# Optimization experiments

Hardware: AMD Instinct MI355X
Metric: run time of the kernel (lower is better)

Reference implementation:

```python
import jax, jax.numpy as jnp
from jax import lax
import numpy as np

D_MODEL = 1024
BATCH = 8
SEQ = 2048
DEPTH = 1

MIX_WIDTH = D_MODEL
HG_WIDTH = MIX_WIDTH // 2
HG_HEAD_DIM = 128
HG_HEADS = HG_WIDTH // HG_HEAD_DIM
GL_WIDTH = MIX_WIDTH - HG_WIDTH
GL_HEADS = 4
GL_DV = GL_WIDTH // GL_HEADS
GL_DK = GL_DV // 2
GL_QK = GL_HEADS * GL_DK
GATE_RANK = 16
GATE_TAU = 16.0
CHUNK = 16
N_GROUPS = 8
EXPERTS_PER_GROUP = 8
N_EXPERTS = N_GROUPS * EXPERTS_PER_GROUP
TOP_K = 2
D_EXPERT = D_MODEL // 2
MOE_BLOCK = 128
DEEPNORM_ALPHA = (2.0 * DEPTH) ** 0.25
DEEPNORM_BETA = (8.0 * DEPTH) ** -0.25
LN_EPS = 1e-5
IN_SPLITS = (HG_WIDTH, HG_WIDTH, HG_WIDTH, HG_WIDTH, GL_QK, GL_QK, GL_WIDTH, GATE_RANK, GL_WIDTH)
IN_COLS = sum(IN_SPLITS)


def layer_norm(x, g, b):
    xf = x.astype(jnp.float32)
    mu = jnp.mean(xf, -1, keepdims=True)
    var = jnp.mean(jnp.square(xf - mu), -1, keepdims=True)
    return ((xf - mu) * lax.rsqrt(var + LN_EPS) * g.astype(jnp.float32) + b.astype(jnp.float32)).astype(x.dtype)


def head_rms_norm(o, gain):
    B, T, H, dv = o.shape
    o = o * lax.rsqrt(jnp.mean(jnp.square(o), -1, keepdims=True) + LN_EPS)
    return o.reshape(B, T, H * dv) * gain.astype(jnp.float32)


def to_chunks(t):
    B, T, H, d = t.shape
    return t.reshape(B, T // CHUNK, CHUNK, H, d).transpose(0, 3, 1, 2, 4)


def chunk_gla(q, k, v, log_g):
    B, T, H, dk = q.shape
    dv = v.shape[-1]
    q, k, v, lg = [to_chunks(t.astype(jnp.float32)) for t in (q, k, v, log_g)]
    b = jnp.cumsum(lg, axis=3)
    b_last = b[..., -1:, :]
    causal = jnp.tril(jnp.ones((CHUNK, CHUNK), bool))[:, :, None]
    diff = b[..., :, None, :] - b[..., None, :, :]
    decay = jnp.exp(jnp.where(causal, diff, -jnp.inf))
    scores = jnp.einsum('bhntsk,bhnsk->bhnts', q[..., :, None, :] * decay, k)
    o_intra = jnp.einsum('bhnts,bhnsv->bhntv', scores, v)
    u = jnp.einsum('bhnsk,bhnsv->bhnkv', k * jnp.exp(b_last - b), v)
    g_chunk = jnp.exp(b_last[..., 0, :])

    def step(S, inp):
        g_n, u_n = inp
        return g_n[..., None] * S + u_n, S

    _, s_prev = lax.scan(step, jnp.zeros((B, H, dk, dv), jnp.float32),
                         (jnp.moveaxis(g_chunk, 2, 0), jnp.moveaxis(u, 2, 0)))
    s_prev = jnp.moveaxis(s_prev, 0, 2)
    o_inter = jnp.einsum('bhntk,bhnkv->bhntv', q * jnp.exp(b), s_prev)
    o = o_intra + o_inter
    return o.transpose(0, 2, 3, 1, 4).reshape(B, T, H, dv)


def hybrid_mixer(x, w_in, w_a2, b_a, lb, norm_h, norm_g, w_out):
    B, T, _ = x.shape
    split_at = [int(i) for i in np.cumsum(IN_SPLITS)[:-1]]
    hq, hf, hi, hg, gq, gk, gv, ga, gg = jnp.split(x @ w_in, split_at, axis=-1)

    f = lb + (1.0 - lb) * jax.nn.sigmoid(hf.astype(jnp.float32))
    o_h = chunk_gla((hq * HG_HEAD_DIM ** -0.5).reshape(B, T, HG_HEADS, HG_HEAD_DIM),
                    (1.0 - f).reshape(B, T, HG_HEADS, HG_HEAD_DIM),
                    hi.reshape(B, T, HG_HEADS, HG_HEAD_DIM),
                    jnp.log(f).reshape(B, T, HG_HEADS, HG_HEAD_DIM))
    o_h = head_rms_norm(o_h, norm_h) * jax.nn.silu(hg.astype(jnp.float32))

    log_a = jax.nn.log_sigmoid((ga @ w_a2 + b_a).astype(jnp.float32)) / GATE_TAU
    o_g = chunk_gla((gq * GL_DK ** -0.5).reshape(B, T, GL_HEADS, GL_DK),
                    gk.reshape(B, T, GL_HEADS, GL_DK),
                    gv.reshape(B, T, GL_HEADS, GL_DV),
                    log_a.reshape(B, T, GL_HEADS, GL_DK))
    o_g = head_rms_norm(o_g, norm_g) * jax.nn.silu(gg.astype(jnp.float32))

    o = jnp.concatenate([o_h, o_g], axis=-1).astype(x.dtype)
    return o @ w_out


def hierarchical_moe(x, w_group_router, w_expert_router, w_gate, w_up, w_down):
    B, T, D = x.shape
    n_tok = B * T
    xf = x.reshape(n_tok, D)
    p_group = jax.nn.softmax((xf @ w_group_router).astype(jnp.float32), axis=-1)
    p_top_group, g_idx = lax.top_k(p_group, 1)
    e_logits = (xf @ w_expert_router).astype(jnp.float32).reshape(n_tok, N_GROUPS, EXPERTS_PER_GROUP)
    e_logits = jnp.take_along_axis(e_logits, g_idx[:, :, None], axis=1)[:, 0]
    p_top, e_local = lax.top_k(jax.nn.softmax(e_logits, axis=-1), TOP_K)
    gates = p_top_group * p_top / jnp.sum(p_top, -1, keepdims=True)
    expert_id = g_idx * EXPERTS_PER_GROUP + e_local

    n_assign = n_tok * TOP_K
    flat_e = expert_id.reshape(-1)
    flat_tok = jnp.repeat(jnp.arange(n_tok, dtype=jnp.int32), TOP_K)
    flat_w = gates.reshape(-1)
    order = jnp.argsort(flat_e)
    sorted_e = flat_e[order]
    counts = jnp.bincount(flat_e, length=N_EXPERTS)
    starts = jnp.cumsum(counts) - counts
    padded = (counts + MOE_BLOCK - 1) // MOE_BLOCK * MOE_BLOCK
    padded_ends = jnp.cumsum(padded)
    padded_starts = padded_ends - padded
    dest = padded_starts[sorted_e] + jnp.arange(n_assign, dtype=jnp.int32) - starts[sorted_e]
    n_blocks = -(-n_assign // MOE_BLOCK) + N_EXPERTS
    n_slots = n_blocks * MOE_BLOCK
    slot_tok = jnp.full((n_slots,), n_tok, jnp.int32).at[dest].set(flat_tok[order])
    slot_w = jnp.zeros((n_slots,), jnp.float32).at[dest].set(flat_w[order])
    block_expert = jnp.minimum(
        jnp.searchsorted(padded_ends, jnp.arange(n_blocks, dtype=jnp.int32) * MOE_BLOCK, side='right'),
        N_EXPERTS - 1)
    x_pad = jnp.concatenate([xf, jnp.zeros((1, D), xf.dtype)], axis=0)
    xb = x_pad[slot_tok].reshape(n_blocks, MOE_BLOCK, D)

    def expert_block(args):
        xb_, e = args
        h = jax.nn.silu(xb_ @ w_gate[e]) * (xb_ @ w_up[e])
        return h @ w_down[e]

    yb = lax.map(expert_block, (xb, block_expert)).reshape(n_slots, D)
    y = jnp.zeros((n_tok + 1, D), jnp.float32).at[slot_tok].add(yb.astype(jnp.float32) * slot_w[:, None])
    return y[:n_tok].astype(x.dtype).reshape(B, T, D)


def setup_inputs(seed: int = 0) -> dict:
    key = jax.random.key(seed)
    ks = jax.random.split(key, 20)
    L = DEPTH
    f32 = jnp.float32

    def nrm(k, shape, scale):
        return jax.random.normal(k, shape, f32) * scale

    col_scale = jnp.concatenate([jnp.full((n,), DEEPNORM_BETA if i in (2, 6) else 1.0, f32)
                                 for i, n in enumerate(IN_SPLITS)])
    return {
        'x': nrm(ks[0], (BATCH, SEQ, D_MODEL), 1.0),
        'w_in': nrm(ks[1], (L, D_MODEL, IN_COLS), D_MODEL ** -0.5) * col_scale,
        'w_a2': nrm(ks[2], (L, GATE_RANK, GL_QK), GATE_RANK ** -0.5),
        'b_a': nrm(ks[3], (L, GL_QK), 0.1),
        'lb_logits': nrm(ks[4], (L + 1, HG_WIDTH), 0.5),
        'norm_h': 1.0 + nrm(ks[5], (L, HG_WIDTH), 0.02),
        'norm_g': 1.0 + nrm(ks[6], (L, GL_WIDTH), 0.02),
        'w_out': nrm(ks[7], (L, MIX_WIDTH, D_MODEL), MIX_WIDTH ** -0.5 * DEEPNORM_BETA),
        'ln1_g': 1.0 + nrm(ks[8], (L, D_MODEL), 0.02),
        'ln1_b': nrm(ks[9], (L, D_MODEL), 0.02),
        'w_group_router': nrm(ks[10], (L, D_MODEL, N_GROUPS), D_MODEL ** -0.5),
        'w_expert_router': nrm(ks[11], (L, D_MODEL, N_EXPERTS), D_MODEL ** -0.5),
        'w_gate': nrm(ks[12], (L, N_EXPERTS, D_MODEL, D_EXPERT), D_MODEL ** -0.5 * DEEPNORM_BETA),
        'w_up': nrm(ks[13], (L, N_EXPERTS, D_MODEL, D_EXPERT), D_MODEL ** -0.5 * DEEPNORM_BETA),
        'w_down': nrm(ks[14], (L, N_EXPERTS, D_EXPERT, D_MODEL), D_EXPERT ** -0.5 * DEEPNORM_BETA),
        'ln2_g': 1.0 + nrm(ks[15], (L, D_MODEL), 0.02),
        'ln2_b': nrm(ks[16], (L, D_MODEL), 0.02),
    }


def reference(x, w_in, w_a2, b_a, lb_logits, norm_h, norm_g, w_out, ln1_g, ln1_b,
              w_group_router, w_expert_router, w_gate, w_up, w_down, ln2_g, ln2_b):
    lb_all = jnp.cumsum(jax.nn.softmax(lb_logits.astype(jnp.float32), axis=0), axis=0)
    for l in range(DEPTH):
        h = hybrid_mixer(x, w_in[l], w_a2[l], b_a[l], lb_all[l], norm_h[l], norm_g[l], w_out[l])
        x = layer_norm(DEEPNORM_ALPHA * x + h, ln1_g[l], ln1_b[l])
        h = hierarchical_moe(x, w_group_router[l], w_expert_router[l], w_gate[l], w_up[l], w_down[l])
        x = layer_norm(DEEPNORM_ALPHA * x + h, ln2_g[l], ln2_b[l])
    return x
```

## Files before the change

### kernel.hip

```cpp
#include <hip/hip_runtime.h>
#include <hip/hip_cooperative_groups.h>
#include <cstdio>
namespace cg = cooperative_groups;

#ifndef SINGLE
#define SINGLE 1
#endif

typedef unsigned short u16;
typedef __attribute__((ext_vector_type(8))) short bf16x8;
typedef __attribute__((ext_vector_type(4))) short bf16x4;
typedef __attribute__((ext_vector_type(4))) float f32x4;
typedef __bf16 bf16x2_t __attribute__((ext_vector_type(2)));
typedef float f32x2_t __attribute__((ext_vector_type(2)));
typedef unsigned u32x4 __attribute__((ext_vector_type(4)));
typedef unsigned u32x2 __attribute__((ext_vector_type(2)));

constexpr int NTOK = 16384;
constexpr int SEQ = 2048;
constexpr int DM = 1024;
constexpr int INC = 3600;
constexpr int NEXP = 64;
constexpr int DEXP = 512;
constexpr int CAP = 32768;
// ... 139 lines not shown
    }
  };

  gload(0);
  sstore(0);
  __syncthreads();
  int cur = 0;
  for (int k0 = 0; k0 < K; k0 += BK) {
    if (k0 + BK < K) gload(k0 + BK);
    const u16* As = As0 + cur * (GEMM_SMEM / 2);
    const u16* Bs = As + BM * LDT;
    {
      bf16x8 af[2][4], bfr[2][4];
#pragma unroll
      for (int ks = 0; ks < 2; ks++) {
#pragma unroll
        for (int mi = 0; mi < 4; mi++) af[ks][mi] = *(const bf16x8*)&As[(wm * 64 + mi * 16 + l15) * LDT + (((ks * 4 + kg) ^ swz) << 3)];
#pragma unroll
        for (int ni = 0; ni < 4; ni++) bfr[ks][ni] = *(const bf16x8*)&Bs[(wn * 64 + ni * 16 + l15) * LDT + (((ks * 4 + kg) ^ swz) << 3)];
      }
      __builtin_amdgcn_sched_barrier(0);
#pragma unroll
      for (int ks = 0; ks < 2; ks++)
#pragma unroll
        for (int mi = 0; mi < 4; mi++)
#pragma unroll
          for (int ni = 0; ni < 4; ni++)
            acc[mi][ni] = __builtin_amdgcn_mfma_f32_16x16x32_bf16(bfr[ks][ni], af[ks][mi], acc[mi][ni], 0, 0, 0);
      __builtin_amdgcn_sched_barrier(0);
    }
    if (k0 + BK < K) sstore(cur ^ 1);
    __syncthreads();
    cur ^= 1;
  }
  epi(acc, wm * 64 + l15, wn * 64 + kg * 4);
}


__device__ void transpose_tile(const float* W, int ld, int N, int k0, int n0, u16* WT, int K, char* smem) {
  u16* T = (u16*)smem;
  const int tid = threadIdx.x;
  __syncthreads();
  {
    const int r = tid >> 4, c4 = (tid & 15) * 4;
#pragma unroll
    for (int i = 0; i < 4; i++) {
      const int k = r + 16 * i;
      float4 v = make_float4(0.f, 0.f, 0.f, 0.f);
      if (n0 + c4 < N) v = *(const float4*)&W[(size_t)(k0 + k) * ld + n0 + c4];
      T[(c4 + 0) * 72 + k] = f2bf(v.x); T[(c4 + 1) * 72 + k] = f2bf(v.y);
      T[(c4 + 2) * 72 + k] = f2bf(v.z); T[(c4 + 3) * 72 + k] = f2bf(v.w);
    }
  }
  __syncthreads();
  {
    const int n = tid >> 2, seg = (tid & 3) * 16;
    if (n0 + n < N) {
      u32x4 a = *(const u32x4*)&T[n * 72 + seg], b = *(const u32x4*)&T[n * 72 + seg + 8];
      *(u32x4*)&WT[(size_t)(n0 + n) * K + k0 + seg] = a;
      *(u32x4*)&WT[(size_t)(n0 + n) * K + k0 + seg + 8] = b;
    }
  }
}
__device__ void phaseP0(const Params& p, char* smem) {
  if (blockIdx.x == 0 && threadIdx.x < 64) p.cnt[threadIdx.x] = 0;
  constexpr int NTI = 57 * 16, NTO = 16 * 16;
  for (int u = blockIdx.x; u < NTI + NTO; u += gridDim.x) {
    if (u < NTI) transpose_tile(p.w_in, INC, INC, (u % 16) * 64, (u / 16) * 64, p.WinT, DM, smem);
    else { const int v = u - NTI; transpose_tile(p.w_out, DM, DM, (v % 16) * 64, (v / 16) * 64, p.WoutT, DM, smem); }
  }
  const size_t n4 = (size_t)NTOK * DM / 4;
  for (size_t i = blockIdx.x * (size_t)256 + threadIdx.x; i < n4; i += (size_t)gridDim.x * 256) {
    float4 v = ((const float4*)p.x)[i];
    uint2 o; o.x = pack2(v.x, v.y); o.y = pack2(v.z, v.w);
    ((uint2*)p.XB)[i] = o;
  }
}

__device__ void phaseA(const Params& p, char* smem) {
  xcd_queue_run(p.bar + QW_BASE, 464, smem + 2 * GEMM_SMEM + 800, [&](int j, int q) {
    const int pj = j >> 1, odd = j & 1;
    int mt, nt;
    if (q < 384) { mt = q / 3; nt = 7 * pj + odd * 4 + q % 3; }
    else if (q < 448) { mt = odd * 64 + (q - 384); nt = 7 * pj + 3; }
    else { mt = 16 * j + (q - 448); nt = 28; }
    const int m0 = mt * 128, n0 = nt * 128;
    const u16* xa = p.XB + (size_t)m0 * DM;
    auto rowf = [&](int r) { return (const void*)(xa + (size_t)r * DM); };
    auto colf = [&](int c) { int n = n0 + c; if (n > INC - 1) n = INC - 1; return (const void*)(p.WinT + (size_t)n * DM); };
    auto epi = [&](f32x4 (&acc)[4][4], int mb, int nb) {
#pragma unroll
      for (int mi = 0; mi < 4; mi++)
#pragma unroll
        for (int ni = 0; ni < 4; ni++) {
          const int m = m0 + mb + mi * 16, n = n0 + nb + ni * 16;
          f32x4 v = acc[mi][ni];
          if (n >= INC) continue;
          if (n >= 512 && n < 1024) {
            const int c = n - 512;
            float lf[4], kf[4];
#pragma unroll
            for (int r = 0; r < 4; r++) {
              float lbv = sigmoidf(p.lb[c + r] - p.lb[512 + c + r]);
              float sg = sigmoidf(v[r]);
              float f = lbv + (1.f - lbv) * sg;
              lf[r] = __logf(f);
              kf[r] = (1.f - lbv) * (1.f - sg);
            }
            *(float4*)&p.LF[(size_t)m * 512 + c] = make_float4(lf[0], lf[1], lf[2], lf[3]);
            uint2 o; o.x = pack2(kf[0], kf[1]); o.y = pack2(kf[2], kf[3]);
            *(uint2*)&p.P[(size_t)m * INC + n] = o;
          } else if (n >= 3072 && n < 3088) {
            *(float4*)&p.GA[(size_t)m * 16 + (n - 3072)] = make_float4(v[0], v[1], v[2], v[3]);
          } else {
            if (n < 512) { v *= 0.08838834764831845f; }
            else if ((n >= 1536 && n < 2048) || n >= 3088) {
#pragma unroll
              for (int r = 0; r < 4; r++) v[r] = siluf(v[r]);
            } else if (n >= 2048 && n < 2304) { v *= 0.125f; }
            uint2 o; o.x = pack2(v[0], v[1]); o.y = pack2(v[2], v[3]);
            *(uint2*)&p.P[(size_t)m * INC + n] = o;
          }
        }
    };
    gemm_tile<true, true>(smem, DM, rowf, colf, INC, epi);
  });
}

__device__ __forceinline__ float dpp_scan_add(float x) {
  int xi;
  xi = __builtin_amdgcn_update_dpp(0, __float_as_int(x), 0x111, 0xf, 0xf, true); x += __int_as_float(xi);
  xi = __builtin_amdgcn_update_dpp(0, __float_as_int(x), 0x112, 0xf, 0xf, true); x += __int_as_float(xi);
  xi = __builtin_amdgcn_update_dpp(0, __float_as_int(x), 0x114, 0xf, 0xf, true); x += __int_as_float(xi);
  xi = __builtin_amdgcn_update_dpp(0, __float_as_int(x), 0x118, 0xf, 0xf, true); x += __int_as_float(xi);
  return x;
}


__device__ __forceinline__ float dpp_row_bcast15(float x) {
  return __int_as_float(__builtin_amdgcn_update_dpp(0, __float_as_int(x), 0x15F, 0xf, 0xf, false));
}
__device__ __forceinline__ float dpp_row_sum(float x) {
  x += __int_as_float(__builtin_amdgcn_update_dpp(0, __float_as_int(x), 0x128, 0xf, 0xf, false));
  x += __int_as_float(__builtin_amdgcn_update_dpp(0, __float_as_int(x), 0x124, 0xf, 0xf, false));
  x += __int_as_float(__builtin_amdgcn_update_dpp(0, __float_as_int(x), 0x122, 0xf, 0xf, false));
  x += __int_as_float(__builtin_amdgcn_update_dpp(0, __float_as_int(x), 0x121, 0xf, 0xf, false));
  return x;
}

#define STAGE() do { } while (0)
__device__ void mid_barrier(const Params& p, char* smem);
__device__ void phaseC(const Params& p, char* smem, int which);
template <int DK, bool HG, int MODE>
__device__ void recur_unit(const Params& p, char* smem, int b, int h, char* img, int nstart, int nstep) {
  constexpr int IMG = (2 * 16 * (DK + 8) + DK * 20 + 128 * 20) * 2 + DK * 4;
  constexpr int NIM = (IMG + 4095) / 4096;
  constexpr int KPT = DK / 16;
  constexpr int NKS = DK / 32;
  constexpr int NKT = DK / 16;
  constexpr int LQ = DK + 8;
  u16* Qt = (u16*)smem;
  u16* Kt = Qt + 16 * LQ;
  u16* KhT = Kt + 16 * LQ;
  u16* VT = KhT + DK * 20;
  float* Gch = (float*)(VT + 128 * 20);
  float* SS = Gch + DK;
  float* Wa = SS + 64;
  u16* GT = (u16*)(smem + 20480);
  u16* OT = (u16*)(smem + 24832);

  const int tid = threadIdx.x, lane = tid & 63, w = tid >> 6, l15 = lane & 15, kg = lane >> 4;
  const int t = tid & 15, kgp = tid >> 4, k0 = kgp * KPT;
  const int qcol = HG ? (h * 128) : (2048 + h * 64);
  const int kcol = HG ? (512 + h * 128) : (2304 + h * 64);
  const int vcol = HG ? (1024 + h * 128) : (2560 + h * 128);
  const int gcol = HG ? (1536 + h * 128) : (3088 + h * 128);
  const int ocol = HG ? (h * 128) : (512 + h * 128);
  const float* gain = HG ? p.norm_h : p.norm_g;

  float ba[KPT];
  if (!HG && MODE == 1) {
    __syncthreads();
    for (int i = tid; i < 16 * 64; i += 256) Wa[i] = p.w_a2[(i >> 6) * 256 + h * 64 + (i & 63)];
#pragma unroll
    for (int i = 0; i < KPT; i++) ba[i] = p.b_a[h * 64 + k0 + i];
    __syncthreads();
  }
  const float g0 = gain[h * 128 + w * 32 + l15], g1 = gain[h * 128 + w * 32 + 16 + l15];

  f32x4 S[NKT][2];
#pragma unroll
  for (int i = 0; i < NKT; i++) { S[i][0] = f32x4{0, 0, 0, 0}; S[i][1] = f32x4{0, 0, 0, 0}; }

  float4 pl[4];
  uint4 pq, pk, pv;
  u16 psg[8];
  u32x4 imA[NIM], imB[NIM];
  u16 psgB[8];
  auto prefetch = [&](int n, u32x4 (&im)[NIM], u16 (&psg)[8]) {
    if (MODE == 2) {
      const char* src = img + (size_t)n * IMG;
#pragma unroll
      for (int i = 0; i < NIM; i++) if (tid * 16 + 4096 * i < IMG) im[i] = *(const u32x4*)(src + tid * 16 + 4096 * i);
      {
        const u32x4 g = *(const u32x4*)(p.P + ((size_t)b * SEQ + n * 16 + (tid >> 4)) * INC + gcol + (tid & 15) * 8);
        psg[0] = (u16)(g[0] & 0xffff); psg[1] = (u16)(g[0] >> 16); psg[2] = (u16)(g[1] & 0xffff); psg[3] = (u16)(g[1] >> 16);
        psg[4] = (u16)(g[2] & 0xffff); psg[5] = (u16)(g[2] >> 16); psg[6] = (u16)(g[3] & 0xffff); psg[7] = (u16)(g[3] >> 16);
      }
      return;
    }
    const size_t tok = (size_t)b * SEQ + n * 16 + t;
    const u16* prow = p.P + tok * INC;
    if (HG) {
      pl[0] = *(const float4*)&p.LF[tok * 512 + h * 128 + k0];
      pl[1] = *(const float4*)&p.LF[tok * 512 + h * 128 + k0 + 4];
      pq = *(const uint4*)&prow[qcol + k0];
      pk = *(const uint4*)&prow[kcol + k0];
    } else {
#pragma unroll
      for (int i = 0; i < 4; i++) pl[i] = *(const float4*)&p.GA[tok * 16 + 4 * i];
      uint2 a = *(const uint2*)&prow[qcol + k0];
      uint2 c = *(const uint2*)&prow[kcol + k0];
      pq.x = a.x; pq.y = a.y; pk.x = c.x; pk.y = c.y;
    }
    pv = *(const uint4*)&prow[vcol + kgp * 8];
  };

  constexpr int PFD = (MODE == 2) ? 2 : 1;
  auto step = [&](int n, u32x4 (&im)[NIM], u16 (&psg)[8]) {
    float sgate[8];
    if (MODE == 2) {
#pragma unroll
      for (int i = 0; i < NIM; i++) if (tid * 16 + 4096 * i < IMG) *(u32x4*)(smem + tid * 16 + 4096 * i) = im[i];
      {
        u32x4 g;
        g[0] = (unsigned)psg[0] | ((unsigned)psg[1] << 16); g[1] = (unsigned)psg[2] | ((unsigned)psg[3] << 16);
        g[2] = (unsigned)psg[4] | ((unsigned)psg[5] << 16); g[3] = (unsigned)psg[6] | ((unsigned)psg[7] << 16);
        *(u32x4*)&GT[(tid >> 4) * 136 + (tid & 15) * 8] = g;
      }
      __builtin_amdgcn_sched_barrier(0);
      if (n + PFD * nstep < SEQ / 16) prefetch(n + PFD * nstep, im, psg);
      __builtin_amdgcn_sched_barrier(0);
    } else {
    float lg[KPT], qv[KPT], kv[KPT];
    if (HG) {
      lg[0] = pl[0].x; lg[1] = pl[0].y; lg[2] = pl[0].z; lg[3] = pl[0].w;
      if (KPT > 4) { lg[4 % KPT] = pl[1].x; lg[5 % KPT] = pl[1].y; lg[6 % KPT] = pl[1].z; lg[7 % KPT] = pl[1].w; }
    } else {
      float ga[16] = {pl[0].x, pl[0].y, pl[0].z, pl[0].w, pl[1].x, pl[1].y, pl[1].z, pl[1].w,
                      pl[2].x, pl[2].y, pl[2].z, pl[2].w, pl[3].x, pl[3].y, pl[3].z, pl[3].w};
      float z[4] = {ba[0], ba[1], ba[2], ba[3]};
#pragma unroll
      for (int r = 0; r < 16; r++) {
        float4 wv = *(const float4*)&Wa[r * 64 + k0];
        z[0] += ga[r] * wv.x; z[1] += ga[r] * wv.y; z[2] += ga[r] * wv.z; z[3] += ga[r] * wv.w;
      }
#pragma unroll
      for (int i = 0; i < 4; i++) {
        float sp = fmaxf(-z[i], 0.f) + __logf(1.f + __expf(-fabsf(z[i])));
        lg[i] = -sp * (1.f / 16.f);
      }
    }
    {
      unsigned qq[4] = {pq.x, pq.y, pq.z, pq.w}, kk[4] = {pk.x, pk.y, pk.z, pk.w};
#pragma unroll
      for (int i = 0; i < KPT / 2; i++) {
        qv[2 * i] = bflo(qq[i]); qv[2 * i + 1] = bfhi(qq[i]);
        kv[2 * i] = bflo(kk[i]); kv[2 * i + 1] = bfhi(kk[i]);
      }
    }
    {
      unsigned vv[4] = {pv.x, pv.y, pv.z, pv.w};
#pragma unroll
      for (int i = 0; i < 4; i++) {
        VT[(kgp * 8 + 2 * i) * 20 + t] = (u16)(vv[i] & 0xffff);
        VT[(kgp * 8 + 2 * i + 1) * 20 + t] = (u16)(vv[i] >> 16);
      }
    }
    __builtin_amdgcn_sched_barrier(0);
    if (n + nstep < SEQ / 16) prefetch(n + nstep, im, psg);
    __builtin_amdgcn_sched_barrier(0);
    float qt[KPT], kt[KPT], kh[KPT];
#pragma unroll
    for (int i = 0; i < KPT; i++) {
      float bcum = dpp_scan_add(lg[i]);
      float bl = dpp_row_bcast15(bcum);
      qt[i] = qv[i] * __expf(bcum);
      kt[i] = kv[i] * __expf(-bcum);
      kh[i] = kv[i] * __expf(bl - bcum);
      if (t == 15) Gch[k0 + i] = __expf(bl);
      KhT[(k0 + i) * 20 + t] = f2bf(kh[i]);
    }
    if (KPT == 8) {
      uint4 a, c;
      a.x = pack2(qt[0], qt[1]); a.y = pack2(qt[2], qt[3]); a.z = pack2(qt[4 % KPT], qt[5 % KPT]); a.w = pack2(qt[6 % KPT], qt[7 % KPT]);
      c.x = pack2(kt[0], kt[1]); c.y = pack2(kt[2], kt[3]); c.z = pack2(kt[4 % KPT], kt[5 % KPT]); c.w = pack2(kt[6 % KPT], kt[7 % KPT]);
      *(uint4*)&Qt[t * LQ + k0] = a;
      *(uint4*)&Kt[t * LQ + k0] = c;
    } else {
      uint2 a, c;
      a.x = pack2(qt[0], qt[1]); a.y = pack2(qt[2], qt[3]);
      c.x = pack2(kt[0], kt[1]); c.y = pack2(kt[2], kt[3]);
      *(uint2*)&Qt[t * LQ + k0] = a;
      *(uint2*)&Kt[t * LQ + k0] = c;
    }
    }
    __syncthreads();
    if (MODE == 1) {
      char* dst = img + (size_t)n * IMG;
#pragma unroll
      for (int i = 0; i < NIM; i++) if (tid * 16 + 4096 * i < IMG) *(u32x4*)(dst + tid * 16 + 4096 * i) = *(const u32x4*)(smem + tid * 16 + 4096 * i);
      __syncthreads();
      return;
    }

    STAGE();
    f32x4 sc = f32x4{0, 0, 0, 0};
    bf16x8 qf[NKS];
#pragma unroll
    for (int st = 0; st < NKS; st++) {
      bf16x4 q0 = *(const bf16x4*)&Qt[l15 * LQ + 32 * st + kg * 4];
      bf16x4 q1 = *(const bf16x4*)&Qt[l15 * LQ + 32 * st + 16 + kg * 4];
      bf16x4 c0 = *(const bf16x4*)&Kt[l15 * LQ + 32 * st + kg * 4];
      bf16x4 c1 = *(const bf16x4*)&Kt[l15 * LQ + 32 * st + 16 + kg * 4];
      qf[st] = bf16x8{q0[0], q0[1], q0[2], q0[3], q1[0], q1[1], q1[2], q1[3]};
      bf16x8 kf = bf16x8{c0[0], c0[1], c0[2], c0[3], c1[0], c1[1], c1[2], c1[3]};
      sc = __builtin_amdgcn_mfma_f32_16x16x32_bf16(kf, qf[st], sc, 0, 0, 0);
    }
    STAGE();
#pragma unroll
    for (int r = 0; r < 4; r++) if (kg * 4 + r > l15) sc[r] = 0.f;
    bf16x4 pA;
    {
      unsigned a = pack2(sc[0], sc[1]), c = pack2(sc[2], sc[3]);
      pA = bf16x4{(short)(a & 0xffff), (short)(a >> 16), (short)(c & 0xffff), (short)(c >> 16)};
    }
    bf16x4 vf[2];
    f32x4 o[2], oin[2];
    bf16x8 sbv[2][NKS];
#pragma unroll
    for (int vt = 0; vt < 2; vt++) {
      vf[vt] = *(const bf16x4*)&VT[(w * 32 + vt * 16 + l15) * 20 + kg * 4];
#pragma unroll
      for (int st = 0; st < NKS; st++) {
        unsigned s0 = pack2(S[2 * st][vt][0], S[2 * st][vt][1]), s1 = pack2(S[2 * st][vt][2], S[2 * st][vt][3]);
        unsigned s2 = pack2(S[2 * st + 1][vt][0], S[2 * st + 1][vt][1]), s3 = pack2(S[2 * st + 1][vt][2], S[2 * st + 1][vt][3]);
        sbv[vt][st] = bf16x8{(short)(s0 & 0xffff), (short)(s0 >> 16), (short)(s1 & 0xffff), (short)(s1 >> 16),
                           (short)(s2 & 0xffff), (short)(s2 >> 16), (short)(s3 & 0xffff), (short)(s3 >> 16)};
      }
    }
    STAGE();
#pragma unroll
    for (int vt = 0; vt < 2; vt++) {
      o[vt] = __builtin_amdgcn_mfma_f32_16x16x16bf16_1k(pA, vf[vt], f32x4{0, 0, 0, 0}, 0, 0, 0);
      oin[vt] = f32x4{0, 0, 0, 0};
#pragma unroll
      for (int st = 0; st < NKS; st++) oin[vt] = __builtin_amdgcn_mfma_f32_16x16x32_bf16(qf[st], sbv[vt][st], oin[vt], 0, 0, 0);
    }
    STAGE();
    bf16x4 khf[NKT];
#pragma unroll
    for (int kt2 = 0; kt2 < NKT; kt2++) {
      khf[kt2] = *(const bf16x4*)&KhT[(16 * kt2 + l15) * 20 + kg * 4];
      float4 g4 = *(const float4*)&Gch[16 * kt2 + kg * 4];
      f32x4 gv = f32x4{g4.x, g4.y, g4.z, g4.w};
      S[kt2][0] *= gv; S[kt2][1] *= gv;
    }
    STAGE();
#pragma unroll
    for (int kt2 = 0; kt2 < NKT; kt2++) {
#pragma unroll
      for (int vt = 0; vt < 2; vt++)
        S[kt2][vt] = __builtin_amdgcn_mfma_f32_16x16x16bf16_1k(khf[kt2], vf[vt], S[kt2][vt], 0, 0, 0);
    }
    STAGE();
    float ss[4];
#pragma unroll
    for (int r = 0; r < 4; r++) {
      o[0][r] += oin[0][r]; o[1][r] += oin[1][r];
      float s = o[0][r] * o[0][r] + o[1][r] * o[1][r];
      s = dpp_row_sum(s);
      ss[r] = s;
    }
    if (l15 == 0) *(float4*)&SS[w * 16 + kg * 4] = make_float4(ss[0], ss[1], ss[2], ss[3]);
    __syncthreads();
    {
      float4 a0 = *(const float4*)&SS[0 * 16 + kg * 4], a1 = *(const float4*)&SS[1 * 16 + kg * 4];
      float4 a2 = *(const float4*)&SS[2 * 16 + kg * 4], a3 = *(const float4*)&SS[3 * 16 + kg * 4];
      float tot[4] = {a0.x + a1.x + a2.x + a3.x, a0.y + a1.y + a2.y + a3.y, a0.z + a1.z + a2.z + a3.z, a0.w + a1.w + a2.w + a3.w};
#pragma unroll
      for (int r = 0; r < 4; r++) {
        const float rstd = rsqrtf(tot[r] * (1.f / 128.f) + LN_EPS);
        const int li = (kg * 4 + r) * 136 + w * 32 + l15;
        sgate[r] = bf2f(GT[li]); sgate[4 + r] = bf2f(GT[li + 16]);
        OT[li] = f2bf(o[0][r] * rstd * g0 * sgate[r]);
        OT[li + 16] = f2bf(o[1][r] * rstd * g1 * sgate[4 + r]);
      }
    }
    __syncthreads();
    *(u32x4*)(p.O + ((size_t)b * SEQ + n * 16 + (tid >> 4)) * DM + ocol + (tid & 15) * 8) = *(const u32x4*)&OT[(tid >> 4) * 136 + (tid & 15) * 8];
  };
  if (MODE == 2) {
    prefetch(0, imA, psg);
    prefetch(1, imB, psgB);
    for (int n = 0; n < SEQ / 16; n += 2) {
      if (n == SEQ / 32) mid_barrier(p, smem);
      step(n, imA, psg); step(n + 1, imB, psgB);
    }
  } else {
    prefetch(nstart, imA, psg);
    for (int n = nstart; n < SEQ / 16; n += nstep) step(n, imA, psg);
  }
}

constexpr size_t IMGH_SZ = (2 * 16 * 136 + 128 * 20 + 128 * 20) * 2 + 128 * 4;
constexpr size_t IMGG_SZ = (2 * 16 * 72 + 64 * 20 + 128 * 20) * 2 + 64 * 4;
__device__ void phaseB0(const Params& p, char* smem) {
  const int nparts = gridDim.x >> 6;
  if ((int)blockIdx.x >= nparts * 64) return;
  const int u = blockIdx.x & 63, part = blockIdx.x >> 6;
  __syncthreads();
  if (u < 32) recur_unit<128, true, 1>(p, smem, u >> 2, u & 3, p.IMGH + (size_t)u * 128 * IMGH_SZ, part, nparts);
  else recur_unit<64, false, 1>(p, smem, (u - 32) >> 2, u & 3, p.IMGG + (size_t)(u - 32) * 128 * IMGG_SZ, part, nparts);
}
__device__ void phaseB(const Params& p, char* smem) {
  if (blockIdx.x >= 64) {
    const int nb = gridDim.x - 64;
    constexpr int NCV = NEXP * 2 * 128, NCV1 = 5632;
    auto conv = [&](int u) {
      const int tile = u & 127, mat = (u >> 7) & 1, e = u >> 8;
      const float* W = (mat ? p.w_up : p.w_gate) + (size_t)e * DM * DEXP;
      u16* WT = (mat ? p.WuT : p.WgT) + (size_t)e * DEXP * DM;
      transpose_tile(W, DEXP, DEXP, (tile & 15) * 64, (tile >> 4) * 64, WT, DM, smem);
    };
    int u = blockIdx.x - 64;
    for (; u < NCV1; u += nb) conv(u);
    mid_barrier(p, smem);
    phaseC(p, smem, 0);
    for (; u < NCV; u += nb) conv(u);
    return;
  }
  for (int u = blockIdx.x; u < 64; u += gridDim.x) {
    __syncthreads();
    if (u < 32) recur_unit<128, true, 2>(p, smem, u >> 2, u & 3, p.IMGH + (size_t)u * 128 * IMGH_SZ, 0, 1);
    else recur_unit<64, false, 2>(p, smem, (u - 32) >> 2, u & 3, p.IMGG + (size_t)(u - 32) * 128 * IMGG_SZ, 0, 1);
  }
}

__device__ void phaseC(const Params& p, char* smem, int which) {
  for (int half = 0; half <= which; half++)
  xcd_queue_run(p.bar + QW_BASE + 512 + 32 * half, 64, smem + 2 * GEMM_SMEM + 800, [&](int j, int q) {
    const int mt = (q >> 3) * 16 + half * 8 + (q & 7), nt = j;
    const int m0 = mt * 128, n0 = nt * 128;
    auto rowf = [&](int r) { return (const void*)(p.O + (size_t)(m0 + r) * DM); };
    auto colf = [&](int c) { return (const void*)(p.WoutT + (size_t)(n0 + c) * DM); };
    auto epi = [&](f32x4 (&acc)[4][4], int mb, int nb) {
#pragma unroll
      for (int mi = 0; mi < 4; mi++)
#pragma unroll
        for (int ni = 0; ni < 4; ni++) {
          const int m = m0 + mb + mi * 16;
          const size_t idx = (size_t)m * DM + n0 + nb + ni * 16;
          float4 xv = *(const float4*)&p.x[idx];
          f32x4 v = acc[mi][ni];
          float* zp = (half == 0) ? (p.LF + ((size_t)((m >> 11) * 1024 + (m & 1023))) * DM + n0 + nb + ni * 16) : (p.Z + idx);
          *(float4*)zp = make_float4(ALPHA * xv.x + v[0], ALPHA * xv.y + v[1], ALPHA * xv.z + v[2], ALPHA * xv.w + v[3]);
        }
    };
    gemm_tile<true, true>(smem, DM, rowf, colf, DM, epi);
  });
}

__device__ __forceinline__ float wave_sum(float v) {
  v = dpp_row_sum(v);
  const int vi = __float_as_int(v);
  return (__int_as_float(__builtin_amdgcn_readlane(vi, 0)) + __int_as_float(__builtin_amdgcn_readlane(vi, 16))) +
         (__int_as_float(__builtin_amdgcn_readlane(vi, 32)) + __int_as_float(__builtin_amdgcn_readlane(vi, 48)));
}

__device__ __forceinline__ void ln_row(const float* zin, const float* g, const float* bb, int lane, float4 (&o)[4]) {
  float4 v[4];
  float s = 0.f;
#pragma unroll
  for (int i = 0; i < 4; i++) { v[i] = *(const float4*)&zin[lane * 4 + 256 * i]; s += v[i].x + v[i].y + v[i].z + v[i].w; }
  const float mu = wave_sum(s) * (1.f / 1024.f);
  float q = 0.f;
#pragma unroll
  for (int i = 0; i < 4; i++) {
    v[i].x -= mu; v[i].y -= mu; v[i].z -= mu; v[i].w -= mu;
    q += v[i].x * v[i].x + v[i].y * v[i].y + v[i].z * v[i].z + v[i].w * v[i].w;
  }
  const float rstd = rsqrtf(wave_sum(q) * (1.f / 1024.f) + LN_EPS);
#pragma unroll
  for (int i = 0; i < 4; i++) {
    float4 gg = *(const float4*)&g[lane * 4 + 256 * i], b4 = *(const float4*)&bb[lane * 4 + 256 * i];
    o[i] = make_float4(v[i].x * rstd * gg.x + b4.x, v[i].y * rstd * gg.y + b4.y, v[i].z * rstd * gg.z + b4.z, v[i].w * rstd * gg.w + b4.w);
  }
}

__device__ void phaseD(const Params& p, char* smem) {
  float* part = (float*)smem;
  float* logits = part + 4 * 16 * 80;
  const int tid = threadIdx.x, lane = tid & 63, w = tid >> 6, l15 = lane & 15, kg = lane >> 4;
  for (int g = blockIdx.x; g < NTOK / 16; g += gridDim.x) {
    const int row0 = g * 16;
    {
      float4 v[4][4];
#pragma unroll
      for (int i = 0; i < 4; i++)
#pragma unroll
        for (int j = 0; j < 4; j++) {
          const int row = row0 + w * 4 + i;
          const float* zr = (row & 1024) ? (p.Z + (size_t)row * DM) : (p.LF + ((size_t)((row >> 11) * 1024 + (row & 1023))) * DM);
          v[i][j] = *(const float4*)&zr[lane * 4 + 256 * j];
        }
#pragma unroll
      for (int i = 0; i < 4; i++) {
        const int row = row0 + w * 4 + i;
        float s = 0.f;
#pragma unroll
        for (int j = 0; j < 4; j++) s += v[i][j].x + v[i][j].y + v[i][j].z + v[i][j].w;
        const float mu = wave_sum(s) * (1.f / 1024.f);
        float q = 0.f;
#pragma unroll
        for (int j = 0; j < 4; j++) {
          v[i][j].x -= mu; v[i][j].y -= mu; v[i][j].z -= mu; v[i][j].w -= mu;
          q += v[i][j].x * v[i][j].x + v[i][j].y * v[i][j].y + v[i][j].z * v[i][j].z + v[i][j].w * v[i][j].w;
        }
        const float rstd = rsqrtf(wave_sum(q) * (1.f / 1024.f) + LN_EPS);
#pragma unroll
        for (int j = 0; j < 4; j++) {
          const float4 gg = *(const float4*)&p.ln1_g[lane * 4 + 256 * j], b4 = *(const float4*)&p.ln1_b[lane * 4 + 256 * j];
          const float4 o = make_float4(v[i][j].x * rstd * gg.x + b4.x, v[i][j].y * rstd * gg.y + b4.y, v[i][j].z * rstd * gg.z + b4.z, v[i][j].w * rstd * gg.w + b4.w);
          *(float4*)&p.X1[(size_t)row * DM + lane * 4 + 256 * j] = o;
          uint2 h; h.x = pack2(o.x, o.y); h.y = pack2(o.z, o.w);
          *(uint2*)&p.X1B[(size_t)row * DM + lane * 4 + 256 * j] = h;
        }
      }
    }
    asm volatile("s_waitcnt vmcnt(0)" ::: "memory");
    __syncthreads();
    f32x4 acc[5];
#pragma unroll
    for (int i = 0; i < 5; i++) acc[i] = f32x4{0, 0, 0, 0};
    const float* xrow = p.X1 + (size_t)(row0 + l15) * DM + 256 * w + 4 * kg;
    struct RB { float4 a; float we[4][4]; float wg[4]; };
    auto rload = [&](int it, RB& r) {
      r.a = *(const float4*)&xrow[16 * it];
      const int kb = 256 * w + 16 * it + 4 * kg;
#pragma unroll
      for (int i = 0; i < 4; i++) {
        const float* we = p.w_er + (size_t)(kb + i) * 64 + l15;
#pragma unroll
        for (int nt = 0; nt < 4; nt++) r.we[i][nt] = we[16 * nt];
        r.wg[i] = (l15 < 8) ? p.w_gr[(size_t)(kb + i) * 8 + l15] : 0.f;
      }
    };
    auto rcomp = [&](const RB& r) {
      const float av[4] = {r.a.x, r.a.y, r.a.z, r.a.w};
#pragma unroll
      for (int i = 0; i < 4; i++) {
#pragma unroll
        for (int nt = 0; nt < 4; nt++) acc[nt] = __builtin_amdgcn_mfma_f32_16x16x4f32(av[i], r.we[i][nt], acc[nt], 0, 0, 0);
        acc[4] = __builtin_amdgcn_mfma_f32_16x16x4f32(av[i], r.wg[i], acc[4], 0, 0, 0);
      }
    };
    {
      RB r0, r1;
      rload(0, r0);
      for (int it = 0; it < 16; it += 2) {
        rload(it + 1, r1);
        rcomp(r0);
        if (it + 2 < 16) rload(it + 2, r0);
        rcomp(r1);
      }
    }
#pragma unroll
    for (int nt = 0; nt < 5; nt++)
#pragma unroll
      for (int r = 0; r < 4; r++) part[(w * 16 + kg * 4 + r) * 80 + nt * 16 + l15] = acc[nt][r];
    __syncthreads();
    for (int idx = tid; idx < 16 * 72; idx += 256) {
      const int r = idx / 72, c = idx % 72;
      logits[r * 72 + c] = part[(0 * 16 + r) * 80 + c] + part[(1 * 16 + r) * 80 + c] + part[(2 * 16 + r) * 80 + c] + part[(3 * 16 + r) * 80 + c];
    }
    __syncthreads();
    if (tid < 16) {
      const float* L = logits + tid * 72;
      const int tok = row0 + tid;
      float gm = L[64]; int gi = 0;
      for (int i = 1; i < 8; i++) if (L[64 + i] > gm) { gm = L[64 + i]; gi = i; }
      float gs = 0.f;
      for (int i = 0; i < 8; i++) gs += expf(L[64 + i] - gm);
      const float pg = 1.f / gs;
      const float* E = L + gi * 8;
      float em = E[0]; int i1 = 0;
      for (int i = 1; i < 8; i++) if (E[i] > em) { em = E[i]; i1 = i; }
      float e2 = -3.0e38f; int i2 = 0;
      for (int i = 0; i < 8; i++) if (i != i1 && E[i] > e2) { e2 = E[i]; i2 = i; }
      const float p1 = 1.f, p2 = expf(e2 - em);
      const float gt1 = pg * p1 / (p1 + p2), gt2 = pg * p2 / (p1 + p2);
      const int ex1 = gi * 8 + i1, ex2 = gi * 8 + i2;
      const int pos1 = atomicAdd(&p.cnt[ex1], 1);
      const int pos2 = atomicAdd(&p.cnt[ex2], 1);
      p.list_tok[ex1 * CAP + pos1] = tok; p.list_gate[ex1 * CAP + pos1] = gt1;
      p.list_tok[ex2 * CAP + pos2] = tok; p.list_gate[ex2 * CAP + pos2] = gt2;
      p.tok_e[tok * 2] = ex1; p.tok_e[tok * 2 + 1] = ex2;
      p.tok_pos[tok * 2] = pos1; p.tok_pos[tok * 2 + 1] = pos2;
    }
    __syncthreads();
  }
}

__device__ __forceinline__ void moe_prefix(const Params& p, int* s_off, int* s_rb) {
  __syncthreads();
  if (threadIdx.x == 0) {
    int o = 0, r = 0;
    for (int e = 0; e < NEXP; e++) {
      s_off[e] = o; s_rb[e] = r;
      int c = p.cnt[e];
      o += c; r += (c + 127) >> 7;
    }
    s_off[NEXP] = o; s_rb[NEXP] = r;
  }
  __syncthreads();
}

__device__ void phaseE1(const Params& p, char* smem) {
  int* s_off = (int*)(smem + 2 * GEMM_SMEM);
  int* s_rb = s_off + 72;
  moe_prefix(p, s_off, s_rb);
  xcd_queue_run(p.bar + QW_BASE + 1024, s_rb[NEXP], smem + 2 * GEMM_SMEM + 800, [&](int j, int q) {
    const int rbg = q, jt = j;
    int e = 0;
    while (s_rb[e + 1] <= rbg) e++;
    const int rb = rbg - s_rb[e];
    const int cnt = p.cnt[e];
    const int rows = min(128, cnt - rb * 128);
    const int* lt = p.list_tok + e * CAP + rb * 128;
    const int slot0 = s_off[e] + rb * 128;
    const int j0 = jt * 64;
    const u16* wg = p.WgT + (size_t)e * DEXP * DM;
    const u16* wu = p.WuT + (size_t)e * DEXP * DM;
    auto rowf = [&](int r) { int rr = r < rows ? r : 0; return (const void*)(p.X1B + (size_t)lt[rr] * DM); };
    auto colf = [&](int c) { return (const void*)(((c & 32) ? wu : wg) + (size_t)(j0 + (c >> 6) * 32 + (c & 31)) * DM); };
    auto epi = [&](f32x4 (&acc)[4][4], int mb, int nb) {
      const int wn = nb >> 6, kg4 = nb & 63;
#pragma unroll
      for (int mi = 0; mi < 4; mi++) {
        const int r = mb + mi * 16;
        if (r < rows) {
#pragma unroll
          for (int ni = 0; ni < 2; ni++) {
            f32x4 gv = acc[mi][ni], uv = acc[mi][ni + 2];
            uint2 o;
            o.x = pack2(siluf(gv[0]) * uv[0], siluf(gv[1]) * uv[1]);
            o.y = pack2(siluf(gv[2]) * uv[2], siluf(gv[3]) * uv[3]);
            *(uint2*)&p.H[(size_t)(slot0 + r) * DEXP + j0 + wn * 32 + ni * 16 + kg4] = o;
          }
        }
      }
    };
    gemm_tile<true, true>(smem, DM, rowf, colf, DEXP, epi);
  });
}

// ... 279 lines not shown
```

Baseline: 1.004 ms.

## Split recurrence work across helper blocks and rebalance mid-barrier overlap with projection

The chunk-parallel first phase of the recurrence is extended to cover chunks 64-127, and that work is spread over the helper blocks in phaseB instead of only the first 64 chunks. The serial MODE-2 scan now hits its mid barrier at chunk 62 rather than 64, and the phaseC output projection split is rebalanced to 56/72 tiles with matching LF/Z row routing, so more of the out-projection overlaps the remaining scan. The weight transpose conversion is rewritten with a double-buffered register prefetch, and with a 512-block grid a set of 64 blocks is made to just wait at the barrier. This adds hardcoded index logic tied to the grid size and sequence length, which is fragile if either changes.

```diff
diff --git a/kernel.hip b/kernel.hip
--- a/kernel.hip
+++ b/kernel.hip
@@ -315,7 +315,7 @@
 __device__ void mid_barrier(const Params& p, char* smem);
 __device__ void phaseC(const Params& p, char* smem, int which);
 template <int DK, bool HG, int MODE>
-__device__ void recur_unit(const Params& p, char* smem, int b, int h, char* img, int nstart, int nstep) {
+__device__ void recur_unit(const Params& p, char* smem, int b, int h, char* img, int nstart, int nstep, int nend) {
   constexpr int IMG = (2 * 16 * (DK + 8) + DK * 20 + 128 * 20) * 2 + DK * 4;
   constexpr int NIM = (IMG + 4095) / 4096;
   constexpr int KPT = DK / 16;
@@ -402,7 +402,7 @@
         *(u32x4*)&GT[(tid >> 4) * 136 + (tid & 15) * 8] = g;
       }
       __builtin_amdgcn_sched_barrier(0);
-      if (n + PFD * nstep < SEQ / 16) prefetch(n + PFD * nstep, im, psg);
+      if (n + PFD * nstep < nend) prefetch(n + PFD * nstep, im, psg);
       __builtin_amdgcn_sched_barrier(0);
     } else {
     float lg[KPT], qv[KPT], kv[KPT];
@@ -441,7 +441,7 @@
       }
     }
     __builtin_amdgcn_sched_barrier(0);
-    if (n + nstep < SEQ / 16) prefetch(n + nstep, im, psg);
+    if (n + nstep < nend) prefetch(n + nstep, im, psg);
     __builtin_amdgcn_sched_barrier(0);
     float qt[KPT], kt[KPT], kh[KPT];
 #pragma unroll
@@ -567,12 +567,12 @@
     prefetch(0, imA, psg);
     prefetch(1, imB, psgB);
     for (int n = 0; n < SEQ / 16; n += 2) {
-      if (n == SEQ / 32) mid_barrier(p, smem);
+      if (n == 62) mid_barrier(p, smem);
       step(n, imA, psg); step(n + 1, imB, psgB);
     }
   } else {
     prefetch(nstart, imA, psg);
-    for (int n = nstart; n < SEQ / 16; n += nstep) step(n, imA, psg);
+    for (int n = nstart; n < nend; n += nstep) step(n, imA, psg);
   }
 }
 
@@ -583,37 +583,78 @@
   if ((int)blockIdx.x >= nparts * 64) return;
   const int u = blockIdx.x & 63, part = blockIdx.x >> 6;
   __syncthreads();
-  if (u < 32) recur_unit<128, true, 1>(p, smem, u >> 2, u & 3, p.IMGH + (size_t)u * 128 * IMGH_SZ, part, nparts);
-  else recur_unit<64, false, 1>(p, smem, (u - 32) >> 2, u & 3, p.IMGG + (size_t)(u - 32) * 128 * IMGG_SZ, part, nparts);
+  if (u < 32) recur_unit<128, true, 1>(p, smem, u >> 2, u & 3, p.IMGH + (size_t)u * 128 * IMGH_SZ, part, nparts, 64);
+  else recur_unit<64, false, 1>(p, smem, (u - 32) >> 2, u & 3, p.IMGG + (size_t)(u - 32) * 128 * IMGG_SZ, part, nparts, 64);
 }
 __device__ void phaseB(const Params& p, char* smem) {
   if (blockIdx.x >= 64) {
-    const int nb = gridDim.x - 64;
+    const bool quiet = (gridDim.x == 512) && (blockIdx.x >= 256) && (blockIdx.x < 320);
+    const int nb = (gridDim.x == 512) ? 384 : ((int)gridDim.x - 64);
+    const int fidx = (gridDim.x == 512) ? ((blockIdx.x < 256) ? (int)blockIdx.x - 64 : (int)blockIdx.x - 128) : ((int)blockIdx.x - 64);
+    if (quiet) { mid_barrier(p, smem); return; }
     constexpr int NCV = NEXP * 2 * 128, NCV1 = 5632;
-    auto conv = [&](int u) {
+    u16* T = (u16*)smem;
+    const int tr = threadIdx.x >> 4, tc4 = (threadIdx.x & 15) * 4;
+    auto cload = [&](int u, float4 (&v)[4]) {
       const int tile = u & 127, mat = (u >> 7) & 1, e = u >> 8;
-      const float* W = (mat ? p.w_up : p.w_gate) + (size_t)e * DM * DEXP;
+      const float* W = (mat ? p.w_up : p.w_gate) + (size_t)e * DM * DEXP + (size_t)((tile & 15) * 64) * DEXP + (tile >> 4) * 64;
+#pragma unroll
+      for (int i = 0; i < 4; i++) v[i] = *(const float4*)&W[(size_t)(tr + 16 * i) * DEXP + tc4];
+    };
+    auto cproc = [&](int u, float4 (&v)[4]) {
+      const int tile = u & 127, mat = (u >> 7) & 1, e = u >> 8;
       u16* WT = (mat ? p.WuT : p.WgT) + (size_t)e * DEXP * DM;
-      transpose_tile(W, DEXP, DEXP, (tile & 15) * 64, (tile >> 4) * 64, WT, DM, smem);
+      const int k0 = (tile & 15) * 64, n0 = (tile >> 4) * 64;
+      __syncthreads();
+#pragma unroll
+      for (int i = 0; i < 4; i++) {
+        const int k = tr + 16 * i;
+        T[(tc4 + 0) * 72 + k] = f2bf(v[i].x); T[(tc4 + 1) * 72 + k] = f2bf(v[i].y);
+        T[(tc4 + 2) * 72 + k] = f2bf(v[i].z); T[(tc4 + 3) * 72 + k] = f2bf(v[i].w);
+      }
+      __syncthreads();
+      const int n = threadIdx.x >> 2, seg = (threadIdx.x & 3) * 16;
+      const u32x4 a = *(const u32x4*)&T[n * 72 + seg], b = *(const u32x4*)&T[n * 72 + seg + 8];
+      *(u32x4*)&WT[(size_t)(n0 + n) * DM + k0 + seg] = a;
+      *(u32x4*)&WT[(size_t)(n0 + n) * DM + k0 + seg + 8] = b;
     };
-    int u = blockIdx.x - 64;
-    for (; u < NCV1; u += nb) conv(u);
+    auto conv_range = [&](int u, int uend) -> int {
+      float4 va[4], vb[4];
+      if (u < uend) cload(u, va);
+      while (u < uend) {
+        if (u + nb < uend) cload(u + nb, vb);
+        cproc(u, va);
+        u += nb;
+        if (u >= uend) break;
+        if (u + nb < uend) cload(u + nb, va);
+        cproc(u, vb);
+        u += nb;
+      }
+      return u;
+    };
+    for (int i = fidx; i < 64 * 64; i += nb) {
+      const int uu = i & 63, n = 64 + (i >> 6);
+      __syncthreads();
+      if (uu < 32) recur_unit<128, true, 1>(p, smem, uu >> 2, uu & 3, p.IMGH + (size_t)uu * 128 * IMGH_SZ, n, 128, n + 1);
+      else recur_unit<64, false, 1>(p, smem, (uu - 32) >> 2, uu & 3, p.IMGG + (size_t)(uu - 32) * 128 * IMGG_SZ, n, 128, n + 1);
+    }
+    int u = conv_range(fidx, NCV1);
     mid_barrier(p, smem);
     phaseC(p, smem, 0);
-    for (; u < NCV; u += nb) conv(u);
+    conv_range(u, NCV);
     return;
   }
   for (int u = blockIdx.x; u < 64; u += gridDim.x) {
     __syncthreads();
-    if (u < 32) recur_unit<128, true, 2>(p, smem, u >> 2, u & 3, p.IMGH + (size_t)u * 128 * IMGH_SZ, 0, 1);
-    else recur_unit<64, false, 2>(p, smem, (u - 32) >> 2, u & 3, p.IMGG + (size_t)(u - 32) * 128 * IMGG_SZ, 0, 1);
+    if (u < 32) recur_unit<128, true, 2>(p, smem, u >> 2, u & 3, p.IMGH + (size_t)u * 128 * IMGH_SZ, 0, 1, SEQ / 16);
+    else recur_unit<64, false, 2>(p, smem, (u - 32) >> 2, u & 3, p.IMGG + (size_t)(u - 32) * 128 * IMGG_SZ, 0, 1, SEQ / 16);
   }
 }
 
 __device__ void phaseC(const Params& p, char* smem, int which) {
   for (int half = 0; half <= which; half++)
-  xcd_queue_run(p.bar + QW_BASE + 512 + 32 * half, 64, smem + 2 * GEMM_SMEM + 800, [&](int j, int q) {
-    const int mt = (q >> 3) * 16 + half * 8 + (q & 7), nt = j;
+  xcd_queue_run(p.bar + QW_BASE + 512 + 32 * half, half ? 72 : 56, smem + 2 * GEMM_SMEM + 800, [&](int j, int q) {
+    const int mt = half ? ((q / 9) * 16 + 7 + q % 9) : ((q / 7) * 16 + q % 7), nt = j;
     const int m0 = mt * 128, n0 = nt * 128;
     auto rowf = [&](int r) { return (const void*)(p.O + (size_t)(m0 + r) * DM); };
     auto colf = [&](int c) { return (const void*)(p.WoutT + (size_t)(n0 + c) * DM); };
@@ -674,7 +715,7 @@
 #pragma unroll
         for (int j = 0; j < 4; j++) {
           const int row = row0 + w * 4 + i;
-          const float* zr = (row & 1024) ? (p.Z + (size_t)row * DM) : (p.LF + ((size_t)((row >> 11) * 1024 + (row & 1023))) * DM);
+          const float* zr = ((row & 2047) >= 896) ? (p.Z + (size_t)row * DM) : (p.LF + ((size_t)((row >> 11) * 1024 + (row & 1023))) * DM);
           v[i][j] = *(const float4*)&zr[lane * 4 + 256 * j];
         }
 #pragma unroll
```

Result: no change. 988.5 us (-1.5%).
